# Optimization experiments

Hardware: AMD Instinct MI355X
Metric: run time of the kernel (lower is better)

Reference implementation:

```python
"""One inference step (DEPTH layers) of a hybrid decoder: parallel gated branches of a causal
Conformer convolution module and chunkwise multi-scale retention (RetNet), merged by per-channel
sigmoid gates and one output projection, followed by a dense squared-ReLU MLP, all with sandwich
RMSNorm (pre- and post-norm around every sub-layer).

Inputs:
  x_prompt   (BATCH, SEQ, D_MODEL)          new sequences, positions 0..SEQ-1
  x_sample   (DEC_BATCH, DEC_SEQ, D_MODEL)  new tokens at positions PAST_LEN..PAST_LEN+DEC_SEQ-1
  cache_conv (DEPTH, DEC_BATCH, CONV_WIDTH-1, CONV_DIM)            last GLU-output rows of the conv branch
  state_ret  (DEPTH, DEC_BATCH, RET_HEADS, RET_QK_DIM, RET_V_DIM)  retention recurrent state
  weights (leading DEPTH axis).
Output tuple:
  y_prompt        (BATCH, SEQ, D_MODEL)
  y_sample        (DEC_BATCH, DEC_SEQ, D_MODEL)
  new_conv_prompt (DEPTH, BATCH, CONV_WIDTH-1, CONV_DIM)
  new_ret_prompt  (DEPTH, BATCH, RET_HEADS, RET_QK_DIM, RET_V_DIM)
  new_conv_sample (DEPTH, DEC_BATCH, CONV_WIDTH-1, CONV_DIM)
  new_ret_sample  (DEPTH, DEC_BATCH, RET_HEADS, RET_QK_DIM, RET_V_DIM)
"""
import jax, jax.numpy as jnp
from jax import lax
import numpy as np

D_MODEL = 1024
BATCH = 8
SEQ = 2048
DEPTH = 1
DEC_BATCH = 128
DEC_SEQ = 1
PAST_LEN = 16384

CONV_DIM = D_MODEL // 2
CONV_WIDTH = 31
RET_HEADS = 4
RET_QK_DIM = 128
RET_V_DIM = 256
RET_QK_WIDTH = RET_HEADS * RET_QK_DIM
RET_V_WIDTH = RET_HEADS * RET_V_DIM
RET_CHUNK = 128
FFN_DIM = 4 * D_MODEL
ROPE_BASE = 10000.0
EPS = 1e-6
IN_SIZES = (CONV_DIM, CONV_DIM, RET_QK_WIDTH, RET_QK_WIDTH, RET_V_WIDTH, RET_V_WIDTH, D_MODEL, D_MODEL)
IN_COLS = sum(IN_SIZES)
IN_SPLITS = [int(s) for s in np.cumsum(IN_SIZES)[:-1]]


def rms_norm(x, w):
    xf = x.astype(jnp.float32)
    y = xf * lax.rsqrt(jnp.mean(xf * xf, axis=-1, keepdims=True) + EPS)
    return (y * w.astype(jnp.float32)).astype(x.dtype)


def layer_norm(x, w, b):
    xf = x.astype(jnp.float32)
    mu = jnp.mean(xf, axis=-1, keepdims=True)
    xc = xf - mu
    y = xc * lax.rsqrt(jnp.mean(xc * xc, axis=-1, keepdims=True) + EPS)
    return (y * w.astype(jnp.float32) + b.astype(jnp.float32)).astype(x.dtype)


def rotary(x, pos):
    half = x.shape[-1] // 2
    freqs = 1.0 / (ROPE_BASE ** jnp.linspace(0.0, 1.0, half, dtype=jnp.float32))
    ang = pos[:, None] * freqs[None, :]
    c = jnp.cos(ang)[None, :, None, :]
    s = jnp.sin(ang)[None, :, None, :]
    x1, x2 = x[..., :half], x[..., half:]
    return jnp.concatenate([x1 * c - x2 * s, x2 * c + x1 * s], axis=-1)


def log_gammas():
    return jnp.log1p(-jnp.exp2(-5.0 - jnp.arange(RET_HEADS, dtype=jnp.float32)))


def retention_chunk(S, q, k, v):
    C = q.shape[1]
    lg = log_gammas()
    idx = jnp.arange(C, dtype=jnp.float32)
    diff = idx[:, None] - idx[None, :]
    causal = diff >= 0
    expo = jnp.where(causal, diff, 0.0)
    decay = jnp.where(causal[None], jnp.exp(expo[None] * lg[:, None, None]), 0.0)
    scores = jnp.einsum('bihd,bjhd->bhij', q, k) * decay[None]
    intra = jnp.einsum('bhij,bjhe->bihe', scores, v)
    q_decay = jnp.exp((idx + 1.0)[:, None] * lg[None, :])
    cross = jnp.einsum('bihd,bhde->bihe', q, S) * q_decay[None, :, :, None]
    k_decay = jnp.exp((C - 1.0 - idx)[:, None] * lg[None, :])
    S_new = jnp.exp(C * lg)[None, :, None, None] * S + jnp.einsum(
        'bjhd,bjhe->bhde', k * k_decay[None, :, :, None], v)
    return S_new, intra + cross


def retention_scan(q, k, v, S0):
    B, T = q.shape[0], q.shape[1]
    chunk = RET_CHUNK if T % RET_CHUNK == 0 else T
    n = T // chunk

    def to_chunks(a):
        return jnp.moveaxis(a.reshape(B, n, chunk, a.shape[2], a.shape[3]), 1, 0)

    def step(S, qkv):
        qc, kc, vc = qkv
        return retention_chunk(S, qc, kc, vc)

    S_fin, o = lax.scan(step, S0, (to_chunks(q), to_chunks(k), to_chunks(v)))
    o = jnp.moveaxis(o, 0, 1).reshape(B, T, RET_HEADS, RET_V_DIM)
    return S_fin, o


def mixer(xn, conv_buf, ret_state, pos, w_in, w_dw, b_dw, conv_ln_w, conv_ln_b,
          w_conv_out, w_ret_out, w_o):
    B, T, _ = xn.shape
    proj = xn @ w_in
    a_val, a_gate, q, k, v, g, gate_a, gate_b = jnp.split(proj, IN_SPLITS, axis=-1)

    u = a_val * jax.nn.sigmoid(a_gate)
    full = jnp.concatenate([conv_buf.astype(u.dtype), u], axis=1)
    conv = lax.conv_general_dilated(
        full, w_dw[:, None, :], window_strides=(1,), padding='VALID',
        dimension_numbers=('NWC', 'WIO', 'NWC'), feature_group_count=CONV_DIM) + b_dw
    new_buf = full[:, full.shape[1] - (CONV_WIDTH - 1):]
    a_out = jax.nn.silu(layer_norm(conv, conv_ln_w, conv_ln_b)) @ w_conv_out

    qf = rotary(q.reshape(B, T, RET_HEADS, RET_QK_DIM).astype(jnp.float32), pos)
    kf = rotary(k.reshape(B, T, RET_HEADS, RET_QK_DIM).astype(jnp.float32), pos) * (RET_QK_DIM ** -0.5)
    vf = v.reshape(B, T, RET_HEADS, RET_V_DIM).astype(jnp.float32)
    S_new, o = retention_scan(qf, kf, vf, ret_state.astype(jnp.float32))
    o = o * lax.rsqrt(jnp.mean(o * o, axis=-1, keepdims=True) + EPS)
    o = o.reshape(B, T, RET_V_WIDTH).astype(xn.dtype)
    b_out = (jax.nn.silu(g) * o) @ w_ret_out

    merged = jax.nn.sigmoid(gate_a) * a_out + jax.nn.sigmoid(gate_b) * b_out
    return merged @ w_o, new_buf, S_new


def block(x, conv_buf, ret_state, pos, p):
    (n_mix_pre, n_mix_post, w_in, w_dw, b_dw, conv_ln_w, conv_ln_b, w_conv_out,
     w_ret_out, w_o, n_ffn_pre, n_ffn_post, w_up, w_down) = p
    m, new_buf, S_new = mixer(rms_norm(x, n_mix_pre), conv_buf, ret_state, pos, w_in, w_dw, b_dw,
                              conv_ln_w, conv_ln_b, w_conv_out, w_ret_out, w_o)
    h = x + rms_norm(m, n_mix_post)
    f = jnp.square(jax.nn.relu(rms_norm(h, n_ffn_pre) @ w_up)) @ w_down
    return h + rms_norm(f, n_ffn_post), new_buf, S_new


def setup_inputs(seed: int = 0) -> dict:
    key = jax.random.key(seed)
    ks = jax.random.split(key, 20)
    f32 = jnp.float32

    def nrm(k, shape, scale):
        return jax.random.normal(k, shape, f32) * scale

    def gain(k, n):
        return 1.0 + nrm(k, (DEPTH, n), 0.02)

    return {
        "x_prompt": nrm(ks[0], (BATCH, SEQ, D_MODEL), 1.0),
        "x_sample": nrm(ks[1], (DEC_BATCH, DEC_SEQ, D_MODEL), 1.0),
        "cache_conv": nrm(ks[2], (DEPTH, DEC_BATCH, CONV_WIDTH - 1, CONV_DIM), 0.5),
        "state_ret": nrm(ks[3], (DEPTH, DEC_BATCH, RET_HEADS, RET_QK_DIM, RET_V_DIM), 0.5),
        "norm_mix_pre": gain(ks[4], D_MODEL),
        "norm_mix_post": gain(ks[5], D_MODEL),
        "w_in": nrm(ks[6], (DEPTH, D_MODEL, IN_COLS), D_MODEL ** -0.5),
        "w_dw": nrm(ks[7], (DEPTH, CONV_WIDTH, CONV_DIM), CONV_WIDTH ** -0.5),
        "b_dw": nrm(ks[8], (DEPTH, CONV_DIM), 0.01),
        "conv_ln_w": gain(ks[9], CONV_DIM),
        "conv_ln_b": nrm(ks[10], (DEPTH, CONV_DIM), 0.01),
        "w_conv_out": nrm(ks[11], (DEPTH, CONV_DIM, D_MODEL), CONV_DIM ** -0.5),
        "w_ret_out": nrm(ks[12], (DEPTH, RET_V_WIDTH, D_MODEL), RET_V_WIDTH ** -0.5),
        "w_o": nrm(ks[13], (DEPTH, D_MODEL, D_MODEL), D_MODEL ** -0.5),
        "norm_ffn_pre": gain(ks[14], D_MODEL),
        "norm_ffn_post": gain(ks[15], D_MODEL),
        "w_ffn_up": nrm(ks[16], (DEPTH, D_MODEL, FFN_DIM), D_MODEL ** -0.5),
        "w_ffn_down": nrm(ks[17], (DEPTH, FFN_DIM, D_MODEL), FFN_DIM ** -0.5),
    }


def reference(x_prompt, x_sample, cache_conv, state_ret, norm_mix_pre, norm_mix_post, w_in,
              w_dw, b_dw, conv_ln_w, conv_ln_b, w_conv_out, w_ret_out, w_o, norm_ffn_pre,
              norm_ffn_post, w_ffn_up, w_ffn_down):
    B, T = x_prompt.shape[0], x_prompt.shape[1]
    Bs, Ts = x_sample.shape[0], x_sample.shape[1]
    pos_p = jnp.arange(T, dtype=jnp.float32)
    pos_s = PAST_LEN + jnp.arange(Ts, dtype=jnp.float32)
    zero_buf = jnp.zeros((B, CONV_WIDTH - 1, CONV_DIM), x_prompt.dtype)
    zero_S = jnp.zeros((B, RET_HEADS, RET_QK_DIM, RET_V_DIM), jnp.float32)

    xp, xs = x_prompt, x_sample
    conv_p, ret_p, conv_s, ret_s = [], [], [], []
    for l in range(DEPTH):
        p = (norm_mix_pre[l], norm_mix_post[l], w_in[l], w_dw[l], b_dw[l], conv_ln_w[l],
             conv_ln_b[l], w_conv_out[l], w_ret_out[l], w_o[l], norm_ffn_pre[l],
             norm_ffn_post[l], w_ffn_up[l], w_ffn_down[l])
        xp, cb, sp = block(xp, zero_buf, zero_S, pos_p, p)
        xs, cbs, ss = block(xs, cache_conv[l], state_ret[l], pos_s, p)
        conv_p.append(cb)
        ret_p.append(sp)
        conv_s.append(cbs)
        ret_s.append(ss)

    new_conv_prompt = jnp.stack(conv_p)
    new_ret_prompt = jnp.stack(ret_p)
    new_conv_sample = jnp.stack(conv_s)
    new_ret_sample = jnp.stack(ret_s)
    return (xp, xs, new_conv_prompt, new_ret_prompt, new_conv_sample, new_ret_sample)
```

## Files before the change

kernel.hip:

```cpp
#include <hip/hip_runtime.h>
#include <hip/hip_cooperative_groups.h>
#include <cstdio>
#include <cstdint>
namespace cg = cooperative_groups;

#define LAS __attribute__((address_space(3)))
typedef unsigned short bf16_t;
typedef short bf16x8 __attribute__((ext_vector_type(8)));
typedef float f32x4 __attribute__((ext_vector_type(4)));
typedef unsigned u32x4 __attribute__((ext_vector_type(4)));
typedef unsigned u32x2 __attribute__((ext_vector_type(2)));

constexpr int DM = 1024, NB = 8, SEQ = 2048, MP = NB * SEQ  , MS = 128, RT = MP + MS  ;
constexpr int CD = 512, CW = 31, NH = 4, DK = 128, DV = 256, FF = 4096, NIN = 6144;
constexpr float EPS = 1e-6f;
constexpr size_t O_NCP = (size_t)RT * DM;
constexpr size_t O_NRP = O_NCP + (size_t)NB * 30 * CD;
constexpr size_t O_NCS = O_NRP + (size_t)NB * NH * DK * DV;
constexpr size_t O_NRS = O_NCS + (size_t)MS * 30 * CD;
constexpr size_t WS_CTL = 0, WS_BAR = 4096, WS_WIN = 131072, WS_WCO = WS_WIN + (size_t)NIN * DM * 2, WS_WRO = WS_WCO + (size_t)DM * CD * 2,
                 WS_WO = WS_WRO + (size_t)DM * DM * 2, WS_WUP = WS_WO + (size_t)DM * DM * 2, WS_WDN = WS_WUP + (size_t)FF * DM * 2,
                 WS_ACT = WS_WDN + (size_t)FF * DM * 2;
constexpr size_t A_U = 0, A_Q = A_U + (size_t)RT * 512 * 2, A_K = A_Q + (size_t)RT * 512 * 2, A_V = A_K + (size_t)RT * 512 * 2,
                 A_SG = A_V + (size_t)RT * 1024 * 2, A_SA = A_SG + (size_t)RT * 1024 * 2, A_SB = A_SA + (size_t)RT * 1024 * 2,
                 A_AACT = A_SB + (size_t)RT * 1024 * 2, A_END = A_AACT + (size_t)RT * 512 * 2;
constexpr size_t A_M2 = (size_t)RT * 1024 * 2  , A_HN = 0  , A_F = 0  , A_UP = (size_t)RT * 1024 * 4;
static_assert(A_UP + (size_t)RT * FF * 2 <= A_END, "act region");
constexpr size_t WS_SSQ = WS_ACT + A_END, WS_END = WS_SSQ + (size_t)MP * 16 * 4;
constexpr size_t WS_XCH = WS_END;
constexpr size_t WS_XCHS = WS_XCH + 3 * 64 * 256 * 4 * 4;
constexpr size_t WS_END2 = WS_XCHS + 3 * 8 * 16 * 32 * 4;
constexpr size_t CTL_XCNT = 20480;
constexpr size_t CTL_XCNTS = CTL_XCNT + 3 * 64 * 256;
constexpr size_t CTL_ZERO = CTL_XCNTS + 3 * 8 * 256;
static_assert(CTL_ZERO <= WS_WIN, "control words");
constexpr int LDS_BYTES = 147456;

struct Ctx {
    const float *xp, *xs, *cache_conv, *state_ret, *n_mix_pre, *n_mix_post, *w_in, *w_dw, *b_dw, *ln_w, *ln_b, *w_co, *w_ro, *w_o,
        *n_ffn_pre, *n_ffn_post, *w_up, *w_dn;
    float* out; unsigned char* ws;
};

__device__ __forceinline__ unsigned pk2(float lo, float hi) { unsigned r; asm volatile("v_cvt_pk_bf16_f32 %0, %1, %2" : "=v"(r) : "v"(lo), "v"(hi)); return r; }
__device__ __forceinline__ float bflo(unsigned w) { return __uint_as_float(w << 16); }
__device__ __forceinline__ float bfhi(unsigned w) { return __uint_as_float(w & 0xffff0000u); }
__device__ __forceinline__ float bf2f(bf16_t b) { return __uint_as_float(((unsigned)b) << 16); }
__device__ __forceinline__ unsigned pack_u8x4(float a, float b, float c, float d) {
    return (unsigned)(a * 255.0f + 0.5f) | ((unsigned)(b * 255.0f + 0.5f) << 8) | ((unsigned)(c * 255.0f + 0.5f) << 16) | ((unsigned)(d * 255.0f + 0.5f) << 24);
}
__device__ __forceinline__ float u8f(unsigned w, int k) { return (float)((w >> (8 * k)) & 0xffu) * (1.0f / 255.0f); }
__device__ __forceinline__ float sigm(float x) { return __builtin_amdgcn_rcpf(1.0f + __expf(-x)); }
__device__ __forceinline__ float wave_sum(float v) {
#pragma unroll
    for (int o = 1; o < 64; o <<= 1) v += __shfl_xor(v, o);
    return v;
}
#define LDS_WAIT() asm volatile("s_waitcnt lgkmcnt(0)" ::: "memory")
__device__ __forceinline__ int otid() { int t = threadIdx.x; asm volatile("" : "+v"(t)); return t; }
__device__ __forceinline__ const float* xrow(const Ctx& c, int row) { return row < MP ? c.xp + (size_t)row * DM : c.xs + (size_t)(row - MP) * DM; }

namespace pg8 {
constexpr int BM = 256, BK = 64, HALF = 128, HTB = HALF * BK * 2, STAGE_BYTES = 8 * HTB, NXCD = 8, WGM = 8;
__host__ __device__ __forceinline__ int lds_byte(int r, int c) { const int st = (r >> 4) * 2 + (c >> 5), rr = r & 15, cc = c & 31, ob = rr * 64 + cc * 2; return st * 1024 + (ob ^ (((ob >> 9) & 1) << 5)); }
__host__ __device__ __forceinline__ void stage_rc(int b, int& R, int& C) { const int st = b / 1024, sb = b % 1024, swz = sb ^ (((sb >> 9) & 1) << 5); R = (st >> 1) * 16 + swz / 64; C = (st & 1) * 32 + (swz % 64) / 2; }
__host__ __device__ __forceinline__ int perm32(int rho) { const int n = rho >> 4, i = rho & 15; return 8 * (i >> 2) + 4 * n + (i & 3); }
struct Unit { int pm, pn; };
struct Gemm { const bf16_t* A; const bf16_t* Bt; int M, N, K; const float* ssq = nullptr; };
struct StaticOrder {
    int nM, nN, nwg, G, c;
    __device__ void init(int M, int N, int G_, int c_) { nM = M / BM; nN = N / BM; nwg = nM * nN; G = G_; c = c_; }
    __device__ bool next(int i, Unit& u) const {
        const long L = (long)i * G + c; if (L >= nwg) return false;
        int wgid = (int)L; { const int q = nwg / NXCD, r = nwg % NXCD, xcd = wgid % NXCD, off = wgid / NXCD; wgid = (xcd < r ? xcd * (q + 1) : r * (q + 1) + (xcd - r) * q) + off; }
        const int nig = WGM * nN, gid = wgid / nig, fm = gid * WGM, gsz = (nM - fm) < WGM ? (nM - fm) : WGM;
        u.pm = fm + ((wgid % nig) % gsz); u.pn = (wgid % nig) / gsz; return true;
    }
};
template <class Epi, bool ALIGN_EPI = false, bool SP2 = true, bool HNORM = false>
__device__ __forceinline__ void gemm_phase(LAS unsigned char* lds, const Gemm g, const StaticOrder& S, const Epi& E) {
    int tid_ = threadIdx.x; asm volatile("" : "+v"(tid_));
    const int tid = tid_, wid = __builtin_amdgcn_readfirstlane(tid >> 6), lane = tid & 63, wr = wid >> 2, wc = wid & 3, fr = lane & 15, fq = lane >> 4;
    const int K = g.K, nt = K / BK;
    unsigned voffA[2], voffB[2];
#pragma unroll
    for (int i = 0; i < 2; ++i) { int R, C; stage_rc(tid * 16 + i * 8192, R, C); const int Rb = (R & ~31) + perm32(R & 31);
        voffA[i] = (unsigned)(R * K + C) * 2u; voffB[i] = (unsigned)(Rb * K + C) * 2u; }
    const size_t kstep = (size_t)(BK * 2);
    const size_t hstep = (size_t)HALF * K * 2;
    const size_t tstep = 2 * hstep;
    const unsigned ldsw = (unsigned)wid * 1024u;
    const int aoff = lds_byte(wr * 64 + fr, fq * 8), boff = lds_byte(wc * 32 + fr, fq * 8);
#define PG8_SA(b, h) (((b) * 2 + (h)) * HTB)
#define PG8_SB(b, h) ((4 + (b) * 2 + (h)) * HTB)
// ... 9 lines not shown
#define PG8_SCHED __builtin_amdgcn_sched_barrier(0)
    Unit cur, nxt; int ui = 0;
    if (!S.next(0, cur)) return;
    f32x4 acc[2][2][4][2];
#pragma unroll
    for (int a = 0; a < 2; ++a)
#pragma unroll
        for (int b = 0; b < 2; ++b)
#pragma unroll
            for (int m = 0; m < 4; ++m)
#pragma unroll
                for (int n = 0; n < 2; ++n) acc[a][b][m][n] = (f32x4){0.f, 0.f, 0.f, 0.f};
    bf16x8 At[4][2], B0[2][2], B1[2][2];
    const char* cA = (const char*)g.A + (size_t)cur.pm * tstep; const char* cB = (const char*)g.Bt + (size_t)cur.pn * tstep;
    LAS float* hrt = (LAS float*)(lds + STAGE_BYTES);
    if constexpr (HNORM) {
        if (tid < 256) { const float* q = g.ssq + (size_t)(cur.pm * 256 + tid) * 16; float r[4];
#pragma unroll
            for (int hh = 0; hh < 4; ++hh) { const f32x4 v = *(const f32x4*)(q + 4 * hh); r[hh] = 1.0f / sqrtf(((v.x + v.y) + (v.z + v.w)) * (1.0f / 256.0f) + 1e-6f); }
            *(LAS f32x4*)(hrt + tid * 4) = (f32x4){r[0] / r[1], r[1] / r[2], r[2] / r[3], r[3]}; }
        asm volatile("s_waitcnt vmcnt(0) lgkmcnt(0)" ::: "memory"); PG8_BAR;
    }
    if constexpr (SP2) {
        PG8_STAGE(PG8_SB(0, 0), cB, voffB); PG8_STAGE(PG8_SB(0, 1), cB + hstep, voffB); PG8_STAGE(PG8_SA(0, 0), cA, voffA); PG8_STAGE(PG8_SA(0, 1), cA + hstep, voffA);
        if (wr == 1) PG8_BAR;
        PG8_WAIT_V(2); PG8_BAR;
        PG8_STAGE(PG8_SB(1, 0), cB + kstep, voffB); PG8_STAGE(PG8_SA(1, 0), cA + kstep, voffA); PG8_STAGE(PG8_SB(1, 1), cB + hstep + kstep, voffB);
        PG8_WAIT_V(6); PG8_BAR;
    } else {
    PG8_STAGE(PG8_SB(0, 0), cB, voffB); PG8_STAGE(PG8_SA(0, 0), cA, voffA); PG8_STAGE(PG8_SB(0, 1), cB + hstep, voffB); PG8_STAGE(PG8_SA(0, 1), cA + hstep, voffA);
// ... 111 lines not shown
                const float sn = __sinf(r) * sc, cs = __cosf(r) * sc;
                o1[p] = x1[p] * cs - x2[p] * sn; o2[p] = x2[p] * cs + x1[p] * sn;
            }
            bf16_t* dst = (bf16_t*)(act + (isk ? A_K : A_Q)) + (size_t)row * 512 + h * 128 + i0;
            u32x2 w1, w2; w1.x = pk2(o1[0], o1[1]); w1.y = pk2(o1[2], o1[3]); w2.x = pk2(o2[0], o2[1]); w2.y = pk2(o2[2], o2[3]);
            *(u32x2*)dst = w1; *(u32x2*)(dst + 64) = w2;
        } else {
            const int seg = (col - 2048) >> 10, cc = (col - 2048) & 1023;
            float f[8] = {v0[0], v0[1], v0[2], v0[3], v1[0], v1[1], v1[2], v1[3]};
            if (seg == 1) {
#pragma unroll
                for (int j = 0; j < 8; ++j) f[j] = f[j] * sigm(f[j]);
            } else if (seg >= 2) {
#pragma unroll
                for (int j = 0; j < 8; ++j) f[j] = sigm(f[j]);
                u32x2 b; b.x = pack_u8x4(f[0], f[1], f[2], f[3]); b.y = pack_u8x4(f[4], f[5], f[6], f[7]);
                *(u32x2*)(act + A_SA + (size_t)(seg - 2) * ((size_t)RT * 1024) + (size_t)row * 1024 + cc) = b;
                return;
            }
            u32x4 w; w.x = pk2(f[0], f[1]); w.y = pk2(f[2], f[3]); w.z = pk2(f[4], f[5]); w.w = pk2(f[6], f[7]);
            *(u32x4*)((bf16_t*)(act + A_V + (size_t)seg * ((size_t)RT * 1024 * 2)) + (size_t)row * 1024 + cc) = w;
        }
    } else if constexpr (KIND == EK_CO) {
        const u32x2 g = *(const u32x2*)(act + A_SA + (size_t)row * 1024 + col);
        u32x4 w; w.x = pk2(v0[0] * u8f(g.x, 0), v0[1] * u8f(g.x, 1)); w.y = pk2(v0[2] * u8f(g.x, 2), v0[3] * u8f(g.x, 3));
        w.z = pk2(v1[0] * u8f(g.y, 0), v1[1] * u8f(g.y, 1)); w.w = pk2(v1[2] * u8f(g.y, 2), v1[3] * u8f(g.y, 3));
        *(u32x4*)((bf16_t*)(act + A_SB) + (size_t)row * 1024 + col) = w;
    } else if constexpr (KIND == EK_RO) {
        u32x4* p = (u32x4*)((bf16_t*)(act + A_SB) + (size_t)row * 1024 + col); const u32x4 t = *p;
        const u32x2 g = *(const u32x2*)(act + A_SA + (size_t)RT * 1024 + (size_t)row * 1024 + col);
        u32x4 w; w.x = pk2(bflo(t.x) + v0[0] * u8f(g.x, 0), bfhi(t.x) + v0[1] * u8f(g.x, 1)); w.y = pk2(bflo(t.y) + v0[2] * u8f(g.x, 2), bfhi(t.y) + v0[3] * u8f(g.x, 3));
        w.z = pk2(bflo(t.z) + v1[0] * u8f(g.y, 0), bfhi(t.z) + v1[1] * u8f(g.y, 1)); w.w = pk2(bflo(t.w) + v1[2] * u8f(g.y, 2), bfhi(t.w) + v1[3] * u8f(g.y, 3));
        *p = w;
    } else if constexpr (KIND == EK_WO) {
        u32x4 w; w.x = pk2(v0[0], v0[1]); w.y = pk2(v0[2], v0[3]); w.z = pk2(v1[0], v1[1]); w.w = pk2(v1[2], v1[3]);
        *(u32x4*)((bf16_t*)(act + A_M2) + (size_t)row * DM + col) = w;
    } else if constexpr (KIND == EK_UP) {
        float f[8] = {v0[0], v0[1], v0[2], v0[3], v1[0], v1[1], v1[2], v1[3]};
#pragma unroll
        for (int j = 0; j < 8; ++j) { const float r = fmaxf(f[j], 0.f); f[j] = r * r; }
        u32x4 w; w.x = pk2(f[0], f[1]); w.y = pk2(f[2], f[3]); w.z = pk2(f[4], f[5]); w.w = pk2(f[6], f[7]);
        *(u32x4*)((bf16_t*)(act + A_UP) + (size_t)row * FF + col) = w;
    } else {
        u32x4 w; w.x = pk2(v0[0], v0[1]); w.y = pk2(v0[2], v0[3]); w.z = pk2(v1[0], v1[1]); w.w = pk2(v1[2], v1[3]);
        *(u32x4*)((bf16_t*)(act + A_F) + (size_t)row * DM + col) = w;
    }
}

template <int KIND> struct Epi {
    static constexpr bool AFTER_DRAIN = false;
    Ctx c;
    __device__ __forceinline__ void operator()(const f32x4 (&acc)[2][2][4][2], const pg8::Unit& u, int wr, int wc, int fr, int fq) const {
#pragma unroll
        for (int ai = 0; ai < 2; ++ai)
#pragma unroll
            for (int m = 0; m < 4; ++m) {
                const int row = u.pm * 256 + ai * 128 + wr * 64 + m * 16 + fr;
#pragma unroll
                for (int bj = 0; bj < 2; ++bj) epi8<KIND>(c, row, u.pn * 256 + bj * 128 + wc * 32 + 8 * fq, acc[ai][bj][m][0], acc[ai][bj][m][1]);
            }
    }
};

__device__ __forceinline__ void row_rms_exchange(const Ctx& c, int set, const f32x4 (&v)[2][2][4][2], const pg8::Unit& u, int wr, int wc, int fr, int fq, LAS unsigned char* lds, int tid) {
    LAS float* P = (LAS float*)lds;
    LAS float* S = (LAS float*)(lds + 8192);
    unsigned* slots = (unsigned*)(c.ws + WS_XCH) + (size_t)set * 64 * 256 * 4;
    unsigned* cnt = (unsigned*)(c.ws + WS_CTL + CTL_XCNT) + (size_t)(set * 64 + u.pm) * 64;
#pragma unroll
    for (int ai = 0; ai < 2; ++ai)
#pragma unroll
        for (int m = 0; m < 4; ++m) {
            float q = 0.f;
#pragma unroll
// ... 36 lines not shown
        bf16_t* MB = (bf16_t*)(c.ws + WS_ACT + A_M2); bf16_t* HN = (bf16_t*)(c.ws + WS_ACT + A_HN);
#pragma unroll
        for (int bj = 0; bj < 2; ++bj) {
            const int col = u.pn * 256 + bj * 128 + wc * 32 + 8 * fq;
            const f32x4 g0 = *(const f32x4*)(c.n_mix_post + col), g1 = *(const f32x4*)(c.n_mix_post + col + 4);
#pragma unroll
            for (int ai = 0; ai < 2; ++ai)
#pragma unroll
                for (int m = 0; m < 4; ++m) { const int rl = ai * 128 + wr * 64 + m * 16 + fr; const float rs = S[rl]; const size_t ro = (size_t)(u.pm * 256 + rl) * DM + col;
                    const f32x4 x0 = __builtin_nontemporal_load((const f32x4*)(c.xp + ro)), x1 = __builtin_nontemporal_load((const f32x4*)(c.xp + ro + 4));
                    const f32x4 h0 = x0 + acc[ai][bj][m][0] * rs * g0, h1 = x1 + acc[ai][bj][m][1] * rs * g1;
                    acc[ai][bj][m][0] = h0; acc[ai][bj][m][1] = h1;
                    u32x4 w; w.x = pk2(h0[0], h0[1]); w.y = pk2(h0[2], h0[3]); w.z = pk2(h1[0], h1[1]); w.w = pk2(h1[2], h1[3]);
                    *(u32x4*)(MB + ro) = w; }
        }
        row_rms_exchange(c, 2, acc, u, wr, wc, fr, fq, lds, tid);
#pragma unroll
        for (int bj = 0; bj < 2; ++bj) {
            const int col = u.pn * 256 + bj * 128 + wc * 32 + 8 * fq;
            const f32x4 g0 = *(const f32x4*)(c.n_ffn_pre + col), g1 = *(const f32x4*)(c.n_ffn_pre + col + 4);
#pragma unroll
            for (int ai = 0; ai < 2; ++ai)
#pragma unroll
                for (int m = 0; m < 4; ++m) { const int rl = ai * 128 + wr * 64 + m * 16 + fr; const float rs = S[rl]; const size_t ro = (size_t)(u.pm * 256 + rl) * DM + col;
                    const f32x4 a = acc[ai][bj][m][0] * rs * g0, b = acc[ai][bj][m][1] * rs * g1;
                    u32x4 w; w.x = pk2(a[0], a[1]); w.y = pk2(a[2], a[3]); w.z = pk2(b[0], b[1]); w.w = pk2(b[2], b[3]);
                    *(u32x4*)(HN + ro) = w; }
        }
    }
};

__device__ __forceinline__ float small_rms_exchange(const Ctx& c, int set, int mt, int ng, int lane, const f32x4& s0, const f32x4& s1) {
    const int fr = lane & 15, fq = lane >> 4;
    unsigned* slots = (unsigned*)(c.ws + WS_XCHS) + (size_t)((set * 8 + mt) * 16) * 32;
    unsigned* cnt = (unsigned*)(c.ws + WS_CTL + CTL_XCNTS) + (size_t)(set * 8 + mt) * 64;
    float q = ((s0[0] * s0[0] + s0[1] * s0[1]) + (s0[2] * s0[2] + s0[3] * s0[3])) + ((s1[0] * s1[0] + s1[1] * s1[1]) + (s1[2] * s1[2] + s1[3] * s1[3]));
    q += __shfl_xor(q, 16); q += __shfl_xor(q, 32);
    if (fq == 0) __hip_atomic_store(slots + fr * 32 + ng, __float_as_uint(q), __ATOMIC_RELAXED, __HIP_MEMORY_SCOPE_AGENT);
    asm volatile("s_waitcnt vmcnt(0)" ::: "memory");
    if (lane == 0) {
        __hip_atomic_fetch_add(cnt, 1u, __ATOMIC_RELAXED, __HIP_MEMORY_SCOPE_AGENT);
        unsigned sp = 0;
// ... 8 lines not shown
    return 1.0f / sqrtf(t * (1.0f / DM) + EPS);
}
template <int KIND>
__device__ __forceinline__ void small_fused(const Ctx& c, int mt, int ng, int lane, f32x4 s0, f32x4 s1) {
    const int fr = lane & 15, fq = lane >> 4, col = ng * 32 + 8 * fq;
    const size_t ro = (size_t)(MP + mt * 16 + fr) * DM + col;
    bf16_t* MB = (bf16_t*)(c.ws + WS_ACT + A_M2);
    if constexpr (KIND == EK_WO) {
        const float rs = small_rms_exchange(c, 0, mt, ng, lane, s0, s1);
        const float* xr = c.xs + (size_t)(mt * 16 + fr) * DM + col;
        const f32x4 g0 = *(const f32x4*)(c.n_mix_post + col), g1 = *(const f32x4*)(c.n_mix_post + col + 4);
        const f32x4 h0 = *(const f32x4*)xr + s0 * rs * g0, h1 = *(const f32x4*)(xr + 4) + s1 * rs * g1;
        u32x4 w; w.x = pk2(h0[0], h0[1]); w.y = pk2(h0[2], h0[3]); w.z = pk2(h1[0], h1[1]); w.w = pk2(h1[2], h1[3]);
        *(u32x4*)(MB + ro) = w;
        const float rs2 = small_rms_exchange(c, 1, mt, ng, lane, h0, h1);
        const f32x4 p0 = *(const f32x4*)(c.n_ffn_pre + col), p1 = *(const f32x4*)(c.n_ffn_pre + col + 4);
        const f32x4 a = h0 * rs2 * p0, b = h1 * rs2 * p1;
        u32x4 v; v.x = pk2(a[0], a[1]); v.y = pk2(a[2], a[3]); v.z = pk2(b[0], b[1]); v.w = pk2(b[2], b[3]);
        *(u32x4*)((bf16_t*)(c.ws + WS_ACT + A_HN) + ro) = v;
    } else {
        const float rs = small_rms_exchange(c, 2, mt, ng, lane, s0, s1);
        const u32x4 hw = *(const u32x4*)(MB + ro);
        const f32x4 h0 = {bflo(hw.x), bfhi(hw.x), bflo(hw.y), bfhi(hw.y)}, h1 = {bflo(hw.z), bfhi(hw.z), bflo(hw.w), bfhi(hw.w)};
        const f32x4 g0 = *(const f32x4*)(c.n_ffn_post + col), g1 = *(const f32x4*)(c.n_ffn_post + col + 4);
        float* p = c.out + ro;
        *(f32x4*)p = h0 + s0 * rs * g0; *(f32x4*)(p + 4) = h1 + s1 * rs * g1;
    }
}

struct EpiDnFused {
    static constexpr bool AFTER_DRAIN = true;
    Ctx c;
    __device__ __forceinline__ void fused(const f32x4 (&acc)[2][2][4][2], const pg8::Unit& u, int wr, int wc, int fr, int fq, LAS unsigned char* lds, int tid) const {
        row_rms_exchange(c, 0, acc, u, wr, wc, fr, fq, lds, tid);
// ... 2 lines not shown
        for (int bj = 0; bj < 2; ++bj) {
            const int col = u.pn * 256 + bj * 128 + wc * 32 + 8 * fq;
            const f32x4 g0 = *(const f32x4*)(c.n_ffn_post + col), g1 = *(const f32x4*)(c.n_ffn_post + col + 4);
#pragma unroll
            for (int ai = 0; ai < 2; ++ai)
#pragma unroll
                for (int m = 0; m < 4; ++m) { const int rl = ai * 128 + wr * 64 + m * 16 + fr; const float rs = S[rl];
                    float* p = c.out + (size_t)(u.pm * 256 + rl) * DM + col;
                    const u32x4 hw = __builtin_nontemporal_load((const u32x4*)((const bf16_t*)(c.ws + WS_ACT + A_M2) + (size_t)(u.pm * 256 + rl) * DM + col));
                    const f32x4 h0 = {bflo(hw.x), bfhi(hw.x), bflo(hw.y), bfhi(hw.y)}, h1 = {bflo(hw.z), bfhi(hw.z), bflo(hw.w), bfhi(hw.w)};
                    __builtin_nontemporal_store(h0 + acc[ai][bj][m][0] * rs * g0, (f32x4*)p); __builtin_nontemporal_store(h1 + acc[ai][bj][m][1] * rs * g1, (f32x4*)(p + 4)); }
        }
    }
};

template <int KIND, int N, int K, int NI, class BigEpi = Epi<KIND>, bool ALIGN = false, bool HNORM = false>
__device__ __forceinline__ void gemm_all(const Ctx& c, LAS unsigned char* lds, const bf16_t* A, const bf16_t* Bt) {
    {
    {
    pg8::StaticOrder S; S.init(MP, N, gridDim.x, blockIdx.x);
    BigEpi E{c};
    pg8::Gemm g{A, Bt, MP, N, K, (const float*)(c.ws + WS_SSQ)};
    pg8::gemm_phase<BigEpi, ALIGN, true, HNORM>(lds, g, S, E);
    __syncthreads();
    }
    {
    const int tid = otid(), wid = __builtin_amdgcn_readfirstlane(tid >> 6), lane = tid & 63, fr = lane & 15, fq = lane >> 4;
    LAS f32x4* red = (LAS f32x4*)lds;
    constexpr int nitems = 8 * (N / 32), kw = K / 8, KS = kw / 32, KB = KS > 4 ? 4 : KS;
    const unsigned toff = (unsigned)((fr * K + wid * kw + 8 * fq) * 2);
    const unsigned tb0 = (unsigned)((pg8::perm32(fr) * K + wid * kw + 8 * fq) * 2), tb1 = (unsigned)((pg8::perm32(16 + fr) * K + wid * kw + 8 * fq) * 2);
    for (int base = blockIdx.x * NI; base < nitems; base += gridDim.x * NI) {
        f32x4 a0[NI], a1[NI];
#pragma unroll
        for (int q = 0; q < NI; ++q) { a0[q] = (f32x4){0.f, 0.f, 0.f, 0.f}; a1[q] = (f32x4){0.f, 0.f, 0.f, 0.f}; }
#pragma unroll 1
        for (int k0 = 0; k0 < KS; k0 += KB) {
            bf16x8 af[NI][KB], b0[NI][KB], b1[NI][KB];
// ... 4 lines not shown
                for (int ks = 0; ks < KB; ++ks) { af[q][ks] = *(const bf16x8*)(ap + ks * 64 + toff); b0[q][ks] = *(const bf16x8*)(bp + ks * 64 + tb0); b1[q][ks] = *(const bf16x8*)(bp + ks * 64 + tb1); } }
#pragma unroll
            for (int q = 0; q < NI; ++q)
#pragma unroll
                for (int ks = 0; ks < KB; ++ks) { a0[q] = __builtin_amdgcn_mfma_f32_16x16x32_bf16(b0[q][ks], af[q][ks], a0[q], 0, 0, 0); a1[q] = __builtin_amdgcn_mfma_f32_16x16x32_bf16(b1[q][ks], af[q][ks], a1[q], 0, 0, 0); }
        }
#pragma unroll
        for (int q = 0; q < NI; ++q) { red[((q * 8 + wid) * 2 + 0) * 64 + lane] = a0[q]; red[((q * 8 + wid) * 2 + 1) * 64 + lane] = a1[q]; }
        __syncthreads();
        if (wid < NI && base + wid < nitems) {
            f32x4 s0 = red[((wid * 8) * 2 + 0) * 64 + lane], s1 = red[((wid * 8) * 2 + 1) * 64 + lane];
#pragma unroll
            for (int w = 1; w < 8; ++w) { s0 += red[((wid * 8 + w) * 2 + 0) * 64 + lane]; s1 += red[((wid * 8 + w) * 2 + 1) * 64 + lane]; }
            const int item = base + wid, mt = item & 7, ng = item >> 3;
            if constexpr (KIND == EK_WO || KIND == EK_DN) small_fused<KIND>(c, mt, ng, lane, s0, s1);
            else epi8<KIND>(c, MP + mt * 16 + fr, ng * 32 + 8 * fq, s0, s1);
        }
        __syncthreads();
    }
    }
    }
}

__device__ __forceinline__ int map_in(int n) {
    if (n < 512) return 2 * n;
    if (n < 1024) return 2 * (n - 512) + 1;
    if (n < 2048) { const int base = n < 1536 ? 1024 : 1536, cc = n - base, h = cc >> 7, d = cc & 127; return base + h * 128 + 2 * (d & 63) + (d >> 6); }
    return n;
}
struct WItem { const float* W; bf16_t* WT; int K, N, r; bool mapin; };
__device__ __forceinline__ void wt_load(const WItem& w, int lane, f32x4 (&v)[8]) {
    const int nblk = w.N / 32, kb = w.r / nblk, nb = w.r % nblk, k0 = 64 * kb, n0 = 32 * nb, kr = lane >> 3, seg = lane & 7;
    const float* wp = w.W + (size_t)(k0 + kr) * w.N + n0 + seg * 4;
#pragma unroll
    for (int i = 0; i < 8; ++i) v[i] = __builtin_nontemporal_load((const f32x4*)(wp + (size_t)(8 * i) * w.N));
}
__device__ __forceinline__ void wt_finish(const WItem& w, int lane, const f32x4 (&v)[8], LAS float* scr) {
    const int nblk = w.N / 32, kb = w.r / nblk, nb = w.r % nblk, k0 = 64 * kb, n0 = 32 * nb, kr = lane >> 3, seg = lane & 7;
#pragma unroll
    for (int i = 0; i < 8; ++i) { LAS float* d = scr + (8 * i + kr) * 33 + seg * 4; d[0] = v[i][0]; d[1] = v[i][1]; d[2] = v[i][2]; d[3] = v[i][3]; }
    LDS_WAIT();
    const int ch = lane & 7;
#pragma unroll
    for (int j = 0; j < 4; ++j) { const int n = (lane >> 3) + 8 * j; const LAS float* s = scr + (8 * ch) * 33 + n;
        u32x4 o; o.x = pk2(s[0 * 33], s[1 * 33]); o.y = pk2(s[2 * 33], s[3 * 33]); o.z = pk2(s[4 * 33], s[5 * 33]); o.w = pk2(s[6 * 33], s[7 * 33]);
        const int dn = w.mapin ? map_in(n0 + n) : (n0 + n);
        *(u32x4*)(w.WT + (size_t)dn * w.K + k0 + 8 * ch) = o; }
    LDS_WAIT();
}
constexpr int WI_IN = (DM / 64) * (NIN / 32);
constexpr int WI_CO = (CD / 64) * (DM / 32), WI_RO = (DM / 64) * (DM / 32), WI_O = WI_RO, WI_UP = (DM / 64) * (FF / 32), WI_DN = (FF / 64) * (DM / 32);
constexpr int WI_TOTAL = WI_IN + WI_CO + WI_RO + WI_O + WI_UP + WI_DN;

__device__ __forceinline__ void wt_pair(const Ctx& c, int p, int lane, LAS float* scr) {
    int r = 2 * p; WItem w;
    if (r < WI_IN) { w.W = c.w_in; w.WT = (bf16_t*)(c.ws + WS_WIN); w.K = DM; w.N = NIN; w.mapin = true; }
    else if ((r -= WI_IN) < WI_CO) { w.W = c.w_co; w.WT = (bf16_t*)(c.ws + WS_WCO); w.K = CD; w.N = DM; w.mapin = false; }
    else if ((r -= WI_CO) < WI_RO) { w.W = c.w_ro; w.WT = (bf16_t*)(c.ws + WS_WRO); w.K = DM; w.N = DM; w.mapin = false; }
    else if ((r -= WI_RO) < WI_O) { w.W = c.w_o; w.WT = (bf16_t*)(c.ws + WS_WO); w.K = DM; w.N = DM; w.mapin = false; }
    else if ((r -= WI_O) < WI_UP) { w.W = c.w_up; w.WT = (bf16_t*)(c.ws + WS_WUP); w.K = DM; w.N = FF; w.mapin = false; }
    else { r -= WI_UP; w.W = c.w_dn; w.WT = (bf16_t*)(c.ws + WS_WDN); w.K = FF; w.N = DM; w.mapin = false; }
    WItem w1 = w; w.r = r; w1.r = r + 1;
    f32x4 va[8], vb[8];
    wt_load(w, lane, va); wt_load(w1, lane, vb);
    wt_finish(w, lane, va, scr); wt_finish(w1, lane, vb, scr);
}
__device__ __forceinline__ void rms_rows4_to_bf16(const Ctx& c, int row0, int stride, const float* w, bf16_t* XN, int lane) {
    f32x4 v[4][4];
#pragma unroll
    for (int r = 0; r < 4; ++r) { const int row = row0 + r * stride;
        if (row < RT) { const float* x = xrow(c, row);
#pragma unroll
            for (int j = 0; j < 4; ++j) v[r][j] = __builtin_nontemporal_load((const f32x4*)x + 64 * j + lane); } }
#pragma unroll
    for (int r = 0; r < 4; ++r) { const int row = row0 + r * stride;
        if (row < RT) { float s = 0.f;
// ... 394 lines not shown
    if (threadIdx.x == 0) { xst[0] = 0u; xst[1] = 0u; }
    __syncthreads();
    const XcdBarrier xb = xcd_barrier_post((unsigned*)(c.ws + WS_BAR), xst);
    phase0(c, lds);
    if (c.ws == nullptr) grid.sync();
    xcd_barrier(xb);
    gemm_all<EK_IN, NIN, DM, 3, Epi<EK_IN>, true>(c, lds, (const bf16_t*)c.out, (const bf16_t*)(c.ws + WS_WIN));
    xcd_barrier(xb);
    phase2(c, lds, 0);
    xcd_barrier(xb);
    gemm_all<EK_CO, DM, CD, 1, Epi<EK_CO>, true>(c, lds, (const bf16_t*)(act + A_AACT), (const bf16_t*)(c.ws + WS_WCO));
    gemm_all<EK_RO, DM, DM, 1, Epi<EK_RO>, true, true>(c, lds, (const bf16_t*)c.out, (const bf16_t*)(c.ws + WS_WRO));
    xcd_barrier(xb);
    gemm_all<EK_WO, DM, DM, 1, EpiWoFused>(c, lds, (const bf16_t*)(act + A_SB), (const bf16_t*)(c.ws + WS_WO));
    xcd_barrier(xb);
    gemm_all<EK_UP, FF, DM, 4, Epi<EK_UP>, true>(c, lds, (const bf16_t*)(act + A_HN), (const bf16_t*)(c.ws + WS_WUP));
    xcd_barrier(xb);
    gemm_all<EK_DN, DM, FF, 1, EpiDnFused>(c, lds, (const bf16_t*)(act + A_UP), (const bf16_t*)(c.ws + WS_WDN));
}

extern "C" void kernel_launch(void* const* d_in, const int* in_sizes, int n_in, void* d_out, int out_size, void* d_ws, size_t ws_size, hipStream_t stream) {
    static int grid_blocks = 0;
    if (!grid_blocks) {
        if (n_in != 18 || ws_size < WS_END2) { fprintf(stderr, "kernel_launch: unexpected n_in %d / ws_size %zu (need %zu)\n", n_in, ws_size, (size_t)WS_END2); grid_blocks = -1; return; }
        int dev = 0, cus = 0, per_cu = 0;
        hipGetDevice(&dev);
        hipDeviceGetAttribute(&cus, hipDeviceAttributeMultiprocessorCount, dev);
        if (hipFuncSetAttribute((const void*)fwd_megakernel, hipFuncAttributeMaxDynamicSharedMemorySize, LDS_BYTES) != hipSuccess) fprintf(stderr, "kernel_launch: hipFuncSetAttribute failed\n");
        hipOccupancyMaxActiveBlocksPerMultiprocessor(&per_cu, (const void*)fwd_megakernel, 512, LDS_BYTES);
        (void)hipGetLastError();
        if (per_cu < 1) { fprintf(stderr, "kernel_launch: occupancy query says %d blocks per CU\n", per_cu); per_cu = 1; }
        grid_blocks = cus * per_cu; if (grid_blocks > 256) grid_blocks = 256;
    }
    if (grid_blocks < 0) return;
    (void)hipMemsetAsync((char*)d_ws + WS_CTL, 0, CTL_ZERO, stream);
    Ctx c{};
    const float** f = (const float**)&c;
    for (int i = 0; i < 18; ++i) f[i] = (const float*)d_in[i];
    c.out = (float*)d_out; c.ws = (unsigned char*)d_ws;
// ... 5 lines not shown
```

Measured before the change: 761.3 us.

## Fold FFN pre-norm into up-projection: scale weights by gain, rows by rsqrt

Instead of writing a normalized HN activation after the W_o epilogue, the kernel now only publishes per-tile row sum-of-squares partials. The up-projection reads the un-normalized mixer output directly, computes each row's rsqrt factor into LDS at tile start, and applies it in the epilogue. The n_ffn_pre gain is folded into the transposed up-projection weights during weight conversion. Separately, the sigmoid gates are stored as bf16 instead of packed u8, so the conv and retention out-projection epilogues read bf16 gates in place. This removes a full row-exchange sync and one activation write pass, at the cost of a small per-tile prologue and rounding the gain into the weights.

```diff
diff --git a/kernel.hip b/kernel.hip
--- a/kernel.hip
+++ b/kernel.hip
@@ -34,6 +34,8 @@
 constexpr size_t CTL_XCNTS = CTL_XCNT + 3 * 64 * 256;
 constexpr size_t CTL_ZERO = CTL_XCNTS + 3 * 8 * 256;
 static_assert(CTL_ZERO <= WS_WIN, "control words");
+constexpr size_t WS_RS2S = WS_END2;
+constexpr size_t WS_END3 = WS_RS2S + 128 * 4;
 constexpr int LDS_BYTES = 147456;
 
 struct Ctx {
@@ -46,10 +48,6 @@
 __device__ __forceinline__ float bflo(unsigned w) { return __uint_as_float(w << 16); }
 __device__ __forceinline__ float bfhi(unsigned w) { return __uint_as_float(w & 0xffff0000u); }
 __device__ __forceinline__ float bf2f(bf16_t b) { return __uint_as_float(((unsigned)b) << 16); }
-__device__ __forceinline__ unsigned pack_u8x4(float a, float b, float c, float d) {
-    return (unsigned)(a * 255.0f + 0.5f) | ((unsigned)(b * 255.0f + 0.5f) << 8) | ((unsigned)(c * 255.0f + 0.5f) << 16) | ((unsigned)(d * 255.0f + 0.5f) << 24);
-}
-__device__ __forceinline__ float u8f(unsigned w, int k) { return (float)((w >> (8 * k)) & 0xffu) * (1.0f / 255.0f); }
 __device__ __forceinline__ float sigm(float x) { return __builtin_amdgcn_rcpf(1.0f + __expf(-x)); }
 __device__ __forceinline__ float wave_sum(float v) {
 #pragma unroll
@@ -77,7 +75,7 @@
         u.pm = fm + ((wgid % nig) % gsz); u.pn = (wgid % nig) / gsz; return true;
     }
 };
-template <class Epi, bool ALIGN_EPI = false, bool SP2 = true, bool HNORM = false>
+template <class Epi, bool ALIGN_EPI = false, bool SP2 = true, bool HNORM = false, bool RS2TAB = false>
 __device__ __forceinline__ void gemm_phase(LAS unsigned char* lds, const Gemm g, const StaticOrder& S, const Epi& E) {
     int tid_ = threadIdx.x; asm volatile("" : "+v"(tid_));
     const int tid = tid_, wid = __builtin_amdgcn_readfirstlane(tid >> 6), lane = tid & 63, wr = wid >> 2, wc = wid & 3, fr = lane & 15, fq = lane >> 4;
@@ -117,6 +115,10 @@
     bf16x8 At[4][2], B0[2][2], B1[2][2];
     const char* cA = (const char*)g.A + (size_t)cur.pm * tstep; const char* cB = (const char*)g.Bt + (size_t)cur.pn * tstep;
     LAS float* hrt = (LAS float*)(lds + STAGE_BYTES);
+    if constexpr (RS2TAB) {
+        if (tid < 256) { const f32x4 q = *(const f32x4*)(g.ssq + (size_t)(cur.pm * 256 + tid) * 4); hrt[tid] = 1.0f / sqrtf(((q.x + q.y) + (q.z + q.w)) * (1.0f / 1024.0f) + 1e-6f); }
+        asm volatile("s_waitcnt vmcnt(0) lgkmcnt(0)" ::: "memory"); PG8_BAR;
+    }
     if constexpr (HNORM) {
         if (tid < 256) { const float* q = g.ssq + (size_t)(cur.pm * 256 + tid) * 16; float r[4];
 #pragma unroll
@@ -258,23 +260,20 @@
             } else if (seg >= 2) {
 #pragma unroll
                 for (int j = 0; j < 8; ++j) f[j] = sigm(f[j]);
-                u32x2 b; b.x = pack_u8x4(f[0], f[1], f[2], f[3]); b.y = pack_u8x4(f[4], f[5], f[6], f[7]);
-                *(u32x2*)(act + A_SA + (size_t)(seg - 2) * ((size_t)RT * 1024) + (size_t)row * 1024 + cc) = b;
-                return;
             }
             u32x4 w; w.x = pk2(f[0], f[1]); w.y = pk2(f[2], f[3]); w.z = pk2(f[4], f[5]); w.w = pk2(f[6], f[7]);
             *(u32x4*)((bf16_t*)(act + A_V + (size_t)seg * ((size_t)RT * 1024 * 2)) + (size_t)row * 1024 + cc) = w;
         }
     } else if constexpr (KIND == EK_CO) {
-        const u32x2 g = *(const u32x2*)(act + A_SA + (size_t)row * 1024 + col);
-        u32x4 w; w.x = pk2(v0[0] * u8f(g.x, 0), v0[1] * u8f(g.x, 1)); w.y = pk2(v0[2] * u8f(g.x, 2), v0[3] * u8f(g.x, 3));
-        w.z = pk2(v1[0] * u8f(g.y, 0), v1[1] * u8f(g.y, 1)); w.w = pk2(v1[2] * u8f(g.y, 2), v1[3] * u8f(g.y, 3));
-        *(u32x4*)((bf16_t*)(act + A_SB) + (size_t)row * 1024 + col) = w;
+        u32x4* p = (u32x4*)((bf16_t*)(act + A_SA) + (size_t)row * 1024 + col); const u32x4 g = *p;
+        u32x4 w; w.x = pk2(v0[0] * bflo(g.x), v0[1] * bfhi(g.x)); w.y = pk2(v0[2] * bflo(g.y), v0[3] * bfhi(g.y));
+        w.z = pk2(v1[0] * bflo(g.z), v1[1] * bfhi(g.z)); w.w = pk2(v1[2] * bflo(g.w), v1[3] * bfhi(g.w));
+        *p = w;
     } else if constexpr (KIND == EK_RO) {
-        u32x4* p = (u32x4*)((bf16_t*)(act + A_SB) + (size_t)row * 1024 + col); const u32x4 t = *p;
-        const u32x2 g = *(const u32x2*)(act + A_SA + (size_t)RT * 1024 + (size_t)row * 1024 + col);
-        u32x4 w; w.x = pk2(bflo(t.x) + v0[0] * u8f(g.x, 0), bfhi(t.x) + v0[1] * u8f(g.x, 1)); w.y = pk2(bflo(t.y) + v0[2] * u8f(g.x, 2), bfhi(t.y) + v0[3] * u8f(g.x, 3));
-        w.z = pk2(bflo(t.z) + v1[0] * u8f(g.y, 0), bfhi(t.z) + v1[1] * u8f(g.y, 1)); w.w = pk2(bflo(t.w) + v1[2] * u8f(g.y, 2), bfhi(t.w) + v1[3] * u8f(g.y, 3));
+        const u32x4 t = *(const u32x4*)((bf16_t*)(act + A_SA) + (size_t)row * 1024 + col);
+        u32x4* p = (u32x4*)((bf16_t*)(act + A_SB) + (size_t)row * 1024 + col); const u32x4 g = *p;
+        u32x4 w; w.x = pk2(bflo(t.x) + v0[0] * bflo(g.x), bfhi(t.x) + v0[1] * bfhi(g.x)); w.y = pk2(bflo(t.y) + v0[2] * bflo(g.y), bfhi(t.y) + v0[3] * bfhi(g.y));
+        w.z = pk2(bflo(t.z) + v1[0] * bflo(g.z), bfhi(t.z) + v1[1] * bfhi(g.z)); w.w = pk2(bflo(t.w) + v1[2] * bflo(g.w), bfhi(t.w) + v1[3] * bfhi(g.w));
         *p = w;
     } else if constexpr (KIND == EK_WO) {
         u32x4 w; w.x = pk2(v0[0], v0[1]); w.y = pk2(v0[2], v0[3]); w.z = pk2(v1[0], v1[1]); w.w = pk2(v1[2], v1[3]);
@@ -293,15 +292,19 @@
 
 template <int KIND> struct Epi {
     static constexpr bool AFTER_DRAIN = false;
-    Ctx c;
+    Ctx c; const LAS float* tab = nullptr;
     __device__ __forceinline__ void operator()(const f32x4 (&acc)[2][2][4][2], const pg8::Unit& u, int wr, int wc, int fr, int fq) const {
 #pragma unroll
         for (int ai = 0; ai < 2; ++ai)
 #pragma unroll
             for (int m = 0; m < 4; ++m) {
                 const int row = u.pm * 256 + ai * 128 + wr * 64 + m * 16 + fr;
-#pragma unroll
-                for (int bj = 0; bj < 2; ++bj) epi8<KIND>(c, row, u.pn * 256 + bj * 128 + wc * 32 + 8 * fq, acc[ai][bj][m][0], acc[ai][bj][m][1]);
+                float f = 1.0f; if constexpr (KIND == EK_UP) f = tab[ai * 128 + wr * 64 + m * 16 + fr];
+#pragma unroll
+                for (int bj = 0; bj < 2; ++bj) {
+                    if constexpr (KIND == EK_UP) epi8<KIND>(c, row, u.pn * 256 + bj * 128 + wc * 32 + 8 * fq, acc[ai][bj][m][0] * f, acc[ai][bj][m][1] * f);
+                    else epi8<KIND>(c, row, u.pn * 256 + bj * 128 + wc * 32 + 8 * fq, acc[ai][bj][m][0], acc[ai][bj][m][1]);
+                }
             }
     }
 };
@@ -368,18 +371,21 @@
                     u32x4 w; w.x = pk2(h0[0], h0[1]); w.y = pk2(h0[2], h0[3]); w.z = pk2(h1[0], h1[1]); w.w = pk2(h1[2], h1[3]);
                     *(u32x4*)(MB + ro) = w; }
         }
-        row_rms_exchange(c, 2, acc, u, wr, wc, fr, fq, lds, tid);
-#pragma unroll
-        for (int bj = 0; bj < 2; ++bj) {
-            const int col = u.pn * 256 + bj * 128 + wc * 32 + 8 * fq;
-            const f32x4 g0 = *(const f32x4*)(c.n_ffn_pre + col), g1 = *(const f32x4*)(c.n_ffn_pre + col + 4);
+        {
+            LAS float* P = (LAS float*)lds;
+            unsigned* slots = (unsigned*)(c.ws + WS_XCH) + (size_t)2 * 64 * 256 * 4;
 #pragma unroll
             for (int ai = 0; ai < 2; ++ai)
 #pragma unroll
-                for (int m = 0; m < 4; ++m) { const int rl = ai * 128 + wr * 64 + m * 16 + fr; const float rs = S[rl]; const size_t ro = (size_t)(u.pm * 256 + rl) * DM + col;
-                    const f32x4 a = acc[ai][bj][m][0] * rs * g0, b = acc[ai][bj][m][1] * rs * g1;
-                    u32x4 w; w.x = pk2(a[0], a[1]); w.y = pk2(a[2], a[3]); w.z = pk2(b[0], b[1]); w.w = pk2(b[2], b[3]);
-                    *(u32x4*)(HN + ro) = w; }
+                for (int m = 0; m < 4; ++m) { float q = 0.f;
+#pragma unroll
+                    for (int bj = 0; bj < 2; ++bj)
+#pragma unroll
+                        for (int n = 0; n < 2; ++n) { const f32x4 x = acc[ai][bj][m][n]; q += (x[0] * x[0] + x[1] * x[1]) + (x[2] * x[2] + x[3] * x[3]); }
+                    q += __shfl_xor(q, 16); q += __shfl_xor(q, 32);
+                    if (fq == 0) P[(ai * 128 + wr * 64 + m * 16 + fr) * 4 + wc] = q; }
+            __syncthreads();
+            if (tid < 256) slots[(size_t)(u.pm * 256 + tid) * 4 + u.pn] = __float_as_uint((P[tid * 4 + 0] + P[tid * 4 + 1]) + (P[tid * 4 + 2] + P[tid * 4 + 3]));
         }
     }
 };
@@ -418,10 +424,7 @@
         u32x4 w; w.x = pk2(h0[0], h0[1]); w.y = pk2(h0[2], h0[3]); w.z = pk2(h1[0], h1[1]); w.w = pk2(h1[2], h1[3]);
         *(u32x4*)(MB + ro) = w;
         const float rs2 = small_rms_exchange(c, 1, mt, ng, lane, h0, h1);
-        const f32x4 p0 = *(const f32x4*)(c.n_ffn_pre + col), p1 = *(const f32x4*)(c.n_ffn_pre + col + 4);
-        const f32x4 a = h0 * rs2 * p0, b = h1 * rs2 * p1;
-        u32x4 v; v.x = pk2(a[0], a[1]); v.y = pk2(a[2], a[3]); v.z = pk2(b[0], b[1]); v.w = pk2(b[2], b[3]);
-        *(u32x4*)((bf16_t*)(c.ws + WS_ACT + A_HN) + ro) = v;
+        if (ng == 0 && fq == 0) ((float*)(c.ws + WS_RS2S))[mt * 16 + fr] = rs2;
     } else {
         const float rs = small_rms_exchange(c, 2, mt, ng, lane, s0, s1);
         const u32x4 hw = *(const u32x4*)(MB + ro);
@@ -454,14 +457,15 @@
     }
 };
 
-template <int KIND, int N, int K, int NI, class BigEpi = Epi<KIND>, bool ALIGN = false, bool HNORM = false>
+template <int KIND, int N, int K, int NI, class BigEpi = Epi<KIND>, bool ALIGN = false, bool HNORM = false, bool RS2TAB = false>
 __device__ __forceinline__ void gemm_all(const Ctx& c, LAS unsigned char* lds, const bf16_t* A, const bf16_t* Bt) {
     {
     {
     pg8::StaticOrder S; S.init(MP, N, gridDim.x, blockIdx.x);
     BigEpi E{c};
-    pg8::Gemm g{A, Bt, MP, N, K, (const float*)(c.ws + WS_SSQ)};
-    pg8::gemm_phase<BigEpi, ALIGN, true, HNORM>(lds, g, S, E);
+    if constexpr (RS2TAB) E.tab = (const LAS float*)(lds + pg8::STAGE_BYTES);
+    pg8::Gemm g{A, Bt, MP, N, K, RS2TAB ? (const float*)(c.ws + WS_XCH) + (size_t)2 * 64 * 256 * 4 : (const float*)(c.ws + WS_SSQ)};
+    pg8::gemm_phase<BigEpi, ALIGN, true, HNORM, RS2TAB>(lds, g, S, E);
     __syncthreads();
     }
     {
@@ -496,7 +500,8 @@
             for (int w = 1; w < 8; ++w) { s0 += red[((wid * 8 + w) * 2 + 0) * 64 + lane]; s1 += red[((wid * 8 + w) * 2 + 1) * 64 + lane]; }
             const int item = base + wid, mt = item & 7, ng = item >> 3;
             if constexpr (KIND == EK_WO || KIND == EK_DN) small_fused<KIND>(c, mt, ng, lane, s0, s1);
-            else epi8<KIND>(c, MP + mt * 16 + fr, ng * 32 + 8 * fq, s0, s1);
+            else { if constexpr (KIND == EK_UP) { const float f = ((const float*)(c.ws + WS_RS2S))[mt * 16 + fr]; s0 *= f; s1 *= f; }
+                epi8<KIND>(c, MP + mt * 16 + fr, ng * 32 + 8 * fq, s0, s1); }
         }
         __syncthreads();
     }
@@ -510,7 +515,7 @@
     if (n < 2048) { const int base = n < 1536 ? 1024 : 1536, cc = n - base, h = cc >> 7, d = cc & 127; return base + h * 128 + 2 * (d & 63) + (d >> 6); }
     return n;
 }
-struct WItem { const float* W; bf16_t* WT; int K, N, r; bool mapin; };
+struct WItem { const float* W; bf16_t* WT; int K, N, r; bool mapin; const float* kscale; };
 __device__ __forceinline__ void wt_load(const WItem& w, int lane, f32x4 (&v)[8]) {
     const int nblk = w.N / 32, kb = w.r / nblk, nb = w.r % nblk, k0 = 64 * kb, n0 = 32 * nb, kr = lane >> 3, seg = lane & 7;
     const float* wp = w.W + (size_t)(k0 + kr) * w.N + n0 + seg * 4;
@@ -525,7 +530,9 @@
     const int ch = lane & 7;
 #pragma unroll
     for (int j = 0; j < 4; ++j) { const int n = (lane >> 3) + 8 * j; const LAS float* s = scr + (8 * ch) * 33 + n;
-        u32x4 o; o.x = pk2(s[0 * 33], s[1 * 33]); o.y = pk2(s[2 * 33], s[3 * 33]); o.z = pk2(s[4 * 33], s[5 * 33]); o.w = pk2(s[6 * 33], s[7 * 33]);
+        f32x4 ga = {1.f, 1.f, 1.f, 1.f}, gb = {1.f, 1.f, 1.f, 1.f};
+        if (w.kscale) { ga = *(const f32x4*)(w.kscale + k0 + 8 * ch); gb = *(const f32x4*)(w.kscale + k0 + 8 * ch + 4); }
+        u32x4 o; o.x = pk2(s[0 * 33] * ga[0], s[1 * 33] * ga[1]); o.y = pk2(s[2 * 33] * ga[2], s[3 * 33] * ga[3]); o.z = pk2(s[4 * 33] * gb[0], s[5 * 33] * gb[1]); o.w = pk2(s[6 * 33] * gb[2], s[7 * 33] * gb[3]);
         const int dn = w.mapin ? map_in(n0 + n) : (n0 + n);
         *(u32x4*)(w.WT + (size_t)dn * w.K + k0 + 8 * ch) = o; }
     LDS_WAIT();
@@ -536,12 +543,12 @@
 
 __device__ __forceinline__ void wt_pair(const Ctx& c, int p, int lane, LAS float* scr) {
     int r = 2 * p; WItem w;
-    if (r < WI_IN) { w.W = c.w_in; w.WT = (bf16_t*)(c.ws + WS_WIN); w.K = DM; w.N = NIN; w.mapin = true; }
-    else if ((r -= WI_IN) < WI_CO) { w.W = c.w_co; w.WT = (bf16_t*)(c.ws + WS_WCO); w.K = CD; w.N = DM; w.mapin = false; }
-    else if ((r -= WI_CO) < WI_RO) { w.W = c.w_ro; w.WT = (bf16_t*)(c.ws + WS_WRO); w.K = DM; w.N = DM; w.mapin = false; }
-    else if ((r -= WI_RO) < WI_O) { w.W = c.w_o; w.WT = (bf16_t*)(c.ws + WS_WO); w.K = DM; w.N = DM; w.mapin = false; }
-    else if ((r -= WI_O) < WI_UP) { w.W = c.w_up; w.WT = (bf16_t*)(c.ws + WS_WUP); w.K = DM; w.N = FF; w.mapin = false; }
-    else { r -= WI_UP; w.W = c.w_dn; w.WT = (bf16_t*)(c.ws + WS_WDN); w.K = FF; w.N = DM; w.mapin = false; }
+    if (r < WI_IN) { w.W = c.w_in; w.WT = (bf16_t*)(c.ws + WS_WIN); w.K = DM; w.N = NIN; w.mapin = true; w.kscale = nullptr; }
+    else if ((r -= WI_IN) < WI_CO) { w.W = c.w_co; w.WT = (bf16_t*)(c.ws + WS_WCO); w.K = CD; w.N = DM; w.mapin = false; w.kscale = nullptr; }
+    else if ((r -= WI_CO) < WI_RO) { w.W = c.w_ro; w.WT = (bf16_t*)(c.ws + WS_WRO); w.K = DM; w.N = DM; w.mapin = false; w.kscale = nullptr; }
+    else if ((r -= WI_RO) < WI_O) { w.W = c.w_o; w.WT = (bf16_t*)(c.ws + WS_WO); w.K = DM; w.N = DM; w.mapin = false; w.kscale = nullptr; }
+    else if ((r -= WI_O) < WI_UP) { w.W = c.w_up; w.WT = (bf16_t*)(c.ws + WS_WUP); w.K = DM; w.N = FF; w.mapin = false; w.kscale = c.n_ffn_pre; }
+    else { r -= WI_UP; w.W = c.w_dn; w.WT = (bf16_t*)(c.ws + WS_WDN); w.K = FF; w.N = DM; w.mapin = false; w.kscale = nullptr; }
     WItem w1 = w; w.r = r; w1.r = r + 1;
     f32x4 va[8], vb[8];
     wt_load(w, lane, va); wt_load(w1, lane, vb);
@@ -966,7 +973,7 @@
     xcd_barrier(xb);
     gemm_all<EK_WO, DM, DM, 1, EpiWoFused>(c, lds, (const bf16_t*)(act + A_SB), (const bf16_t*)(c.ws + WS_WO));
     xcd_barrier(xb);
-    gemm_all<EK_UP, FF, DM, 4, Epi<EK_UP>, true>(c, lds, (const bf16_t*)(act + A_HN), (const bf16_t*)(c.ws + WS_WUP));
+    gemm_all<EK_UP, FF, DM, 4, Epi<EK_UP>, true, false, true>(c, lds, (const bf16_t*)(act + A_M2), (const bf16_t*)(c.ws + WS_WUP));
     xcd_barrier(xb);
     gemm_all<EK_DN, DM, FF, 1, EpiDnFused>(c, lds, (const bf16_t*)(act + A_UP), (const bf16_t*)(c.ws + WS_WDN));
 }
@@ -974,7 +981,7 @@
 extern "C" void kernel_launch(void* const* d_in, const int* in_sizes, int n_in, void* d_out, int out_size, void* d_ws, size_t ws_size, hipStream_t stream) {
     static int grid_blocks = 0;
     if (!grid_blocks) {
-        if (n_in != 18 || ws_size < WS_END2) { fprintf(stderr, "kernel_launch: unexpected n_in %d / ws_size %zu (need %zu)\n", n_in, ws_size, (size_t)WS_END2); grid_blocks = -1; return; }
+        if (n_in != 18 || ws_size < WS_END3) { fprintf(stderr, "kernel_launch: unexpected n_in %d / ws_size %zu (need %zu)\n", n_in, ws_size, (size_t)WS_END3); grid_blocks = -1; return; }
         int dev = 0, cus = 0, per_cu = 0;
         hipGetDevice(&dev);
         hipDeviceGetAttribute(&cus, hipDeviceAttributeMultiprocessorCount, dev);
```

After: 740.6 us. 2.7% less time.
